# Performance work log

Measured on AMD Instinct MI355X. Metric: run time of the kernel, lower is better.

The kernel has to match this reference:

```python
import math
import jax, jax.numpy as jnp
from jax import lax
import numpy as np

D_MODEL = 1024
BATCH = 2
SEQ = 16384
DEPTH = 4

N_MEM = 256
EPS = 1e-5
N_EVEN = (DEPTH + 1) // 2
N_ODD = DEPTH // 2

SSD_HEADS = 16
SSD_HEAD_DIM = 64
SSD_INNER = SSD_HEADS * SSD_HEAD_DIM
SSD_GROUPS = 2
SSD_STATE = 64
SSD_CONV = 4
SSD_CHUNK = 128
SSD_XBC = SSD_INNER + 2 * SSD_GROUPS * SSD_STATE

GLA_HEADS = 4
GLA_KEY = D_MODEL // 2
GLA_VAL = D_MODEL
GLA_HK = GLA_KEY // GLA_HEADS
GLA_HV = GLA_VAL // GLA_HEADS
GLA_RANK = 16
GLA_TAU = 16.0
GLA_CHUNK = 64

IN_SPLITS = (SSD_INNER, SSD_XBC, SSD_HEADS, GLA_KEY, GLA_KEY, GLA_VAL, GLA_RANK, GLA_VAL)
IN_WIDTH = sum(IN_SPLITS)
MIX_WIDTH = SSD_INNER + GLA_VAL

DIFF_HEADS = 8
DIFF_HEAD_DIM = 64
DIFF_V_DIM = 2 * DIFF_HEAD_DIM
DIFF_QK = DIFF_HEADS * 2 * DIFF_HEAD_DIM
DIFF_QKV = 2 * DIFF_QK + DIFF_HEADS * DIFF_V_DIM
Q_BLOCK = 128

X_HEADS = 4
X_HEAD_DIM = D_MODEL // X_HEADS

D_FF = 4 * D_MODEL


def rmsnorm(x, w):
    xf = x.astype(jnp.float32)
    y = xf * lax.rsqrt(jnp.mean(xf * xf, axis=-1, keepdims=True) + EPS)
    return (y * w.astype(jnp.float32)).astype(x.dtype)


def causal_dwconv(x, w, b):
    k = w.shape[0]
    y = lax.conv_general_dilated(
        x, w[:, None, :].astype(x.dtype), window_strides=(1,), padding=[(k - 1, 0)],
        dimension_numbers=("NWC", "WIO", "NWC"), feature_group_count=x.shape[-1])
    return y + b.astype(x.dtype)


def to_chunks(t, size):
    b, l = t.shape[:2]
    return jnp.moveaxis(t.reshape(b, l // size, size, *t.shape[2:]), 1, 0)


def from_chunks(t):
    nc, b, q = t.shape[:3]
    return jnp.moveaxis(t, 0, 1).reshape(b, nc * q, *t.shape[3:])


def ssd_chunked(x, dt, a, bmat, cmat):
    f32 = jnp.float32
    b, l, h, p = x.shape
    g, n = bmat.shape[2:]
    e = h // g
    xdt = (x.astype(f32) * dt.astype(f32)[..., None]).reshape(b, l, g, e, p)
    loga = (dt.astype(f32) * a.astype(f32)).reshape(b, l, g, e)
    mask = jnp.tril(jnp.ones((SSD_CHUNK, SSD_CHUNK), dtype=bool))[None, :, :, None, None]

    def step(state, inp):
        xc, ac, bc, cc = inp
        cum = jnp.cumsum(ac, axis=1)
        seg = cum[:, :, None] - cum[:, None, :]
        decay = jnp.exp(jnp.where(mask, seg, -jnp.inf))
        scores = jnp.einsum("bqgn,bsgn->bqsg", cc, bc)
        y = jnp.einsum("bqsg,bqsge,bsgep->bqgep", scores, decay, xc)
        y = y + jnp.einsum("bqgn,bgepn->bqgep", cc, state) * jnp.exp(cum)[..., None]
        last = cum[:, -1]
        wts = jnp.exp(last[:, None] - cum)
        state = state * jnp.exp(last)[..., None, None] + jnp.einsum("bsge,bsgep,bsgn->bgepn", wts, xc, bc)
        return state, y

    state0 = jnp.zeros((b, g, e, p, n), f32)
    inputs = (to_chunks(xdt, SSD_CHUNK), to_chunks(loga, SSD_CHUNK),
              to_chunks(bmat.astype(f32), SSD_CHUNK), to_chunks(cmat.astype(f32), SSD_CHUNK))
    _, ys = lax.scan(step, state0, inputs)
    return from_chunks(ys).reshape(b, l, h, p).astype(x.dtype)


def gla_chunked(q, k, v, logg):
    f32 = jnp.float32
    b, l, h, dk = q.shape
    dv = v.shape[-1]
    mask = jnp.tril(jnp.ones((GLA_CHUNK, GLA_CHUNK), dtype=bool))[None, :, :, None, None]

    def step(s_state, inp):
        qc, kc, vc, gc = inp
        cum = jnp.cumsum(gc, axis=1)
        seg = cum[:, :, None] - cum[:, None, :]
        decay = jnp.exp(jnp.where(mask, seg, -jnp.inf))
        scores = jnp.einsum("bqhk,bshk,bqshk->bqsh", qc, kc, decay)
        o = jnp.einsum("bqsh,bshv->bqhv", scores, vc)
        o = o + jnp.einsum("bqhk,bhkv->bqhv", qc * jnp.exp(cum), s_state)
        last = cum[:, -1]
        s_state = s_state * jnp.exp(last)[..., None] + jnp.einsum(
            "bshk,bshv->bhkv", kc * jnp.exp(last[:, None] - cum), vc)
        return s_state, o

    s0 = jnp.zeros((b, h, dk, dv), f32)
    inputs = tuple(to_chunks(t.astype(f32), GLA_CHUNK) for t in (q, k, v, logg))
    _, os_ = lax.scan(step, s0, inputs)
    return from_chunks(os_).astype(v.dtype)


def ssd_gla_mixer(h, w_in, conv_w, conv_b, dt_bias, a_log, d_skip, ssd_norm, gla_w2, gla_b, gla_norm, w_out):
    b, l, _ = h.shape
    proj = h @ w_in
    z, xbc, dt, q, k, v, glr, r = jnp.split(proj, list(np.cumsum(IN_SPLITS)[:-1]), axis=-1)

    xbc = jax.nn.silu(causal_dwconv(xbc, conv_w, conv_b))
    xs, bm, cm = jnp.split(xbc, [SSD_INNER, SSD_INNER + SSD_GROUPS * SSD_STATE], axis=-1)
    xs = xs.reshape(b, l, SSD_HEADS, SSD_HEAD_DIM)
    bm = bm.reshape(b, l, SSD_GROUPS, SSD_STATE)
    cm = cm.reshape(b, l, SSD_GROUPS, SSD_STATE)
    dt = jax.nn.softplus((dt + dt_bias).astype(jnp.float32))
    a = -jnp.exp(a_log.astype(jnp.float32))
    y = ssd_chunked(xs, dt, a, bm, cm) + d_skip[:, None] * xs
    y = y.reshape(b, l, SSD_INNER) * jax.nn.silu(z)
    y = rmsnorm(y.reshape(b, l, SSD_GROUPS, SSD_INNER // SSD_GROUPS),
                ssd_norm.reshape(SSD_GROUPS, SSD_INNER // SSD_GROUPS)).reshape(b, l, SSD_INNER)

    q = q.reshape(b, l, GLA_HEADS, GLA_HK) * (GLA_HK ** -0.5)
    k = k.reshape(b, l, GLA_HEADS, GLA_HK)
    v = v.reshape(b, l, GLA_HEADS, GLA_HV)
    logg = jax.nn.log_sigmoid((glr @ gla_w2 + gla_b).astype(jnp.float32)) / GLA_TAU
    logg = logg.reshape(b, l, GLA_HEADS, GLA_HK)
    o = gla_chunked(q, k, v, logg)
    o = rmsnorm(o, gla_norm).reshape(b, l, GLA_VAL) * jax.nn.silu(r)

    return jnp.concatenate([y, o], axis=-1) @ w_out


def alibi_slopes(n):
    start = 2.0 ** (-8.0 / n)
    return np.array([start ** (i + 1) for i in range(n)], dtype=np.float32)


def diff_attention(h, w_qkv, lam_q1, lam_k1, lam_q2, lam_k2, subln, w_o, lambda_init):
    f32 = jnp.float32
    b, l, _ = h.shape
    qkv = h @ w_qkv
    q, k, v = jnp.split(qkv, [DIFF_QK, 2 * DIFF_QK], axis=-1)
    q = q.reshape(b, l, DIFF_HEADS, 2, DIFF_HEAD_DIM) * (DIFF_HEAD_DIM ** -0.5)
    k = k.reshape(b, l, DIFF_HEADS, 2, DIFF_HEAD_DIM)
    v = v.reshape(b, l, DIFF_HEADS, DIFF_V_DIM)
    lam = (jnp.exp(jnp.sum(lam_q1.astype(f32) * lam_k1.astype(f32)))
           - jnp.exp(jnp.sum(lam_q2.astype(f32) * lam_k2.astype(f32))) + lambda_init)
    slopes = jnp.asarray(alibi_slopes(DIFF_HEADS))[:, None, None]
    nb = l // Q_BLOCK
    qb = jnp.moveaxis(q.reshape(b, nb, Q_BLOCK, DIFF_HEADS, 2, DIFF_HEAD_DIM), 1, 0)
    kpos = jnp.arange(l)

    def block(args):
        qblk, i = args
        qpos = i * Q_BLOCK + jnp.arange(Q_BLOCK)
        dist = (qpos[:, None] - kpos[None, :]).astype(f32)
        bias = jnp.where(dist >= 0, -slopes * dist, -jnp.inf)
        s = jnp.einsum("bqhmd,bkhmd->bhmqk", qblk, k).astype(f32) + bias[None, :, None]
        p = jax.nn.softmax(s, axis=-1)
        attn = p[:, :, 0] - lam * p[:, :, 1]
        return jnp.einsum("bhqk,bkhv->bqhv", attn.astype(v.dtype), v)

    o = from_chunks(lax.map(block, (qb, jnp.arange(nb))))
    o = rmsnorm(o, subln) * (1.0 - lambda_init)
    return o.reshape(b, l, DIFF_HEADS * DIFF_V_DIM) @ w_o


def cross_attention(h, mem_n, wq, wkv, wo):
    b, l, _ = h.shape
    m = mem_n.shape[1]
    q = (h @ wq).reshape(b, l, X_HEADS, X_HEAD_DIM)
    k, v = jnp.split(mem_n @ wkv, 2, axis=-1)
    k = k.reshape(b, m, X_HEADS, X_HEAD_DIM)
    v = v.reshape(b, m, X_HEADS, X_HEAD_DIM)
    s = jnp.einsum("bqhd,bmhd->bhqm", q, k).astype(jnp.float32) * (X_HEAD_DIM ** -0.5)
    p = jax.nn.softmax(s, axis=-1)
    o = jnp.einsum("bhqm,bmhd->bqhd", p.astype(v.dtype), v)
    return o.reshape(b, l, D_MODEL) @ wo


def sq_relu_mlp(h, w1, w2):
    return jnp.square(jax.nn.relu(h @ w1)) @ w2


def setup_inputs(seed: int = 0) -> dict:
    key = jax.random.key(seed)
    ks = iter(jax.random.split(key, 40))

    def nrm(shape, scale):
        return jax.random.normal(next(ks), shape, jnp.float32) * scale

    def gain(shape):
        return 1.0 + nrm(shape, 0.02)

    x = nrm((BATCH, SEQ, D_MODEL), 1.0)
    mem = nrm((BATCH, N_MEM, D_MODEL), 1.0)
    ev_norm = gain((N_EVEN, D_MODEL))
    ev_w_in = nrm((N_EVEN, D_MODEL, IN_WIDTH), D_MODEL ** -0.5)
    ev_conv_w = nrm((N_EVEN, SSD_CONV, SSD_XBC), SSD_CONV ** -0.5)
    ev_conv_b = nrm((N_EVEN, SSD_XBC), 0.01)
    dt0 = jnp.exp(jax.random.uniform(next(ks), (N_EVEN, SSD_HEADS), jnp.float32,
                                     minval=math.log(1e-3), maxval=math.log(1e-1)))
    ev_dt_bias = dt0 + jnp.log(-jnp.expm1(-dt0))
    ev_a_log = jnp.log(jax.random.uniform(next(ks), (N_EVEN, SSD_HEADS), jnp.float32, minval=1.0, maxval=16.0))
    ev_d_skip = gain((N_EVEN, SSD_HEADS))
    ev_ssd_norm = gain((N_EVEN, SSD_INNER))
    ev_gla_w2 = nrm((N_EVEN, GLA_RANK, GLA_KEY), GLA_RANK ** -0.5)
    ev_gla_b = nrm((N_EVEN, GLA_KEY), 0.1)
    ev_gla_norm = gain((N_EVEN, GLA_HV))
    ev_w_out = nrm((N_EVEN, MIX_WIDTH, D_MODEL), MIX_WIDTH ** -0.5)
    od_norm = gain((N_ODD, D_MODEL))
    od_w_qkv = nrm((N_ODD, D_MODEL, DIFF_QKV), D_MODEL ** -0.5)
    od_lam_q1 = nrm((N_ODD, DIFF_HEAD_DIM), 0.1)
    od_lam_k1 = nrm((N_ODD, DIFF_HEAD_DIM), 0.1)
    od_lam_q2 = nrm((N_ODD, DIFF_HEAD_DIM), 0.1)
    od_lam_k2 = nrm((N_ODD, DIFF_HEAD_DIM), 0.1)
    od_subln = gain((N_ODD, DIFF_V_DIM))
    od_w_o = nrm((N_ODD, DIFF_HEADS * DIFF_V_DIM, D_MODEL), (DIFF_HEADS * DIFF_V_DIM) ** -0.5)
    xa_norm = gain((DEPTH, D_MODEL))
    xa_mem_norm = gain((DEPTH, D_MODEL))
    xa_wq = nrm((DEPTH, D_MODEL, D_MODEL), D_MODEL ** -0.5)
    xa_wkv = nrm((DEPTH, D_MODEL, 2 * D_MODEL), D_MODEL ** -0.5)
    xa_wo = nrm((DEPTH, D_MODEL, D_MODEL), D_MODEL ** -0.5)
    mlp_norm = gain((DEPTH, D_MODEL))
    mlp_w1 = nrm((DEPTH, D_MODEL, D_FF), D_MODEL ** -0.5)
# ... rest of the reference not shown
```

## Files before the change

kernel.hip:

```cpp
#include <hip/hip_runtime.h>
#include <hip/hip_cooperative_groups.h>
#include <cstdio>
#include <cstdint>
#include <cmath>
namespace cg = cooperative_groups;

namespace pg8 {
#define PG8_LAS __attribute__((address_space(3)))
typedef unsigned short bf16_t;
typedef short bf16x8 __attribute__((ext_vector_type(8)));
typedef float f32x4 __attribute__((ext_vector_type(4)));
typedef unsigned u32x4 __attribute__((ext_vector_type(4)));
constexpr int BM = 256, BK = 64, HALF = 128, HTB = HALF * BK * 2, STAGE_BYTES = 8 * HTB, NXCD = 8, WGM = 8;

__host__ __device__ __forceinline__ int lds_byte(int r, int c) { const int st = (r >> 4) * 2 + (c >> 5), rr = r & 15, cc = c & 31, ob = rr * 64 + cc * 2; return st * 1024 + (ob ^ (((ob >> 9) & 1) << 5)); }
__host__ __device__ __forceinline__ void stage_rc(int b, int& R, int& C) { const int st = b / 1024, sb = b % 1024, swz = sb ^ (((sb >> 9) & 1) << 5); R = (st >> 1) * 16 + swz / 64; C = (st & 1) * 32 + (swz % 64) / 2; }
__host__ __device__ __forceinline__ int perm32(int rho) { const int n = rho >> 4, i = rho & 15; return 8 * (i >> 2) + 4 * n + (i & 3); }

struct Unit { int pm, pn; };
struct Gemm { const bf16_t* A; const bf16_t* Bt; int M, N, K, lda, ldb; long a_pn, b_pn, b_b; int pm_per_b; };

struct StaticOrder {
    int nM, nN, nwg, G, c;
    __host__ __device__ void init(int M, int N, int G_, int c_) { nM = M / BM; nN = N / BM; nwg = nM * nN; G = G_; c = c_; }
    __host__ __device__ bool next(int i, Unit& u) const {
        const long L = (long)i * G + c; if (L >= nwg) return false;
        int wgid = (int)L; { const int q = nwg / NXCD, r = nwg % NXCD, xcd = wgid % NXCD, off = wgid / NXCD; wgid = (xcd < r ? xcd * (q + 1) : r * (q + 1) + (xcd - r) * q) + off; }
        const int nig = WGM * nN, gid = wgid / nig, fm = gid * WGM, gsz = (nM - fm) < WGM ? (nM - fm) : WGM;
        u.pm = fm + ((wgid % nig) % gsz); u.pn = (wgid % nig) / gsz; return true;
    }
    __device__ __forceinline__ void ptrs(const Unit& u, const Gemm& g, const char*& a, const char*& b) const {
        a = (const char*)(g.A + (size_t)u.pm * BM * g.lda + (size_t)u.pn * g.a_pn);
        b = (const char*)(g.Bt + (size_t)u.pn * g.b_pn + (size_t)(u.pm / g.pm_per_b) * g.b_b);
    }
    __device__ __forceinline__ void a_ready(const Unit&) const {}
    __device__ __forceinline__ void done(const Unit&) const {}
};

__device__ __forceinline__ unsigned cvt_pk_bf16(float lo, float hi) { unsigned r; asm volatile("v_cvt_pk_bf16_f32 %0, %1, %2" : "=v"(r) : "v"(lo), "v"(hi)); return r; }

struct EpiU {
    static constexpr bool PERM = true, AFTER_DRAIN = false;
    int mode;
    bf16_t* O; int ldc; int act; int scale_cols; float scale;
    float* small_out; int small_pn;
    const float* base; float* outf;
    __device__ __forceinline__ void operator()(const f32x4 (&acc)[2][2][4][2], const Unit& u, int wr, int wc, int fr, int fq) const {
        const int row0 = u.pm * BM + wr * 64 + fr; const int col0 = u.pn * BM + wc * 32 + 8 * fq;
        if (mode == 0) {
            if (small_out && u.pn == small_pn) {
                if (wc == 0) {
#pragma unroll
                    for (int ai = 0; ai < 2; ++ai)
#pragma unroll
                        for (int m = 0; m < 4; ++m) { float* p = small_out + (size_t)(row0 + ai * HALF + m * 16) * 32 + 8 * fq; *(f32x4*)p = acc[ai][0][m][0]; *(f32x4*)(p + 4) = acc[ai][0][m][1]; }
                }
                return;
            }
#pragma unroll
            for (int ai = 0; ai < 2; ++ai)
#pragma unroll
                for (int m = 0; m < 4; ++m) { bf16_t* rowp = O + (size_t)(row0 + ai * HALF + m * 16) * ldc + col0;
#pragma unroll
                    for (int bj = 0; bj < 2; ++bj) { f32x4 v0 = acc[ai][bj][m][0], v1 = acc[ai][bj][m][1];
                        if (act == 1) {
#pragma unroll
                            for (int e = 0; e < 4; ++e) { float t0 = fmaxf(v0[e], 0.f), t1 = fmaxf(v1[e], 0.f); v0[e] = t0 * t0; v1[e] = t1 * t1; } }
                        const float sc = (col0 + bj * HALF < scale_cols) ? scale : 1.f;
                        v0 = v0 * sc; v1 = v1 * sc; u32x4 w; w.x = cvt_pk_bf16(v0[0], v0[1]); w.y = cvt_pk_bf16(v0[2], v0[3]); w.z = cvt_pk_bf16(v1[0], v1[1]); w.w = cvt_pk_bf16(v1[2], v1[3]);
                        *(u32x4*)(rowp + bj * HALF) = w; } }
        } else {
#pragma unroll
            for (int ai = 0; ai < 2; ++ai)
#pragma unroll
                for (int m = 0; m < 4; ++m) { const size_t off = (size_t)(row0 + ai * HALF + m * 16) * ldc + col0;
#pragma unroll
                    for (int bj = 0; bj < 2; ++bj) { const float* bp = base + off + bj * HALF; float* op = outf + off + bj * HALF;
                        const f32x4 b0 = *(const f32x4*)bp, b1 = *(const f32x4*)(bp + 4);
                        *(f32x4*)op = b0 + acc[ai][bj][m][0]; *(f32x4*)(op + 4) = b1 + acc[ai][bj][m][1]; } }
        }
    }
};

template <class Epi, class Sched, bool ALIGN_EPI = false, bool SP2 = false>
__device__ __forceinline__ void gemm_phase(PG8_LAS unsigned char* lds, const Gemm g, const Sched& S, const Epi& E, const int tid) {
    const int wid = __builtin_amdgcn_readfirstlane(tid >> 6), lane = tid & 63, wr = wid >> 2, wc = wid & 3, fr = lane & 15, fq = lane >> 4;
    const int K = g.K, nt = K / BK;
    unsigned voffA[2], voffB[2];
#pragma unroll
    for (int i = 0; i < 2; ++i) { int R, C; stage_rc(tid * 16 + i * 8192, R, C); const int Rb = Epi::PERM ? ((R & ~31) + perm32(R & 31)) : R;
        voffA[i] = (unsigned)(R * g.lda + C) * 2u; voffB[i] = (unsigned)(Rb * g.ldb + C) * 2u; }
    const size_t kstep = (size_t)(BK * 2);
    const size_t hstepA = (size_t)HALF * g.lda * 2, hstepB = (size_t)HALF * g.ldb * 2;
    const unsigned ldsw = (unsigned)wid * 1024u;
    const int aoff = lds_byte(wr * 64 + fr, fq * 8), boff = lds_byte(wc * 32 + fr, fq * 8);
#define PG8_SA(b, h) (((b) * 2 + (h)) * HTB)
#define PG8_SB(b, h) ((4 + (b) * 2 + (h)) * HTB)
#define PG8_STAGE(bufoff, gbase, voff) do { _Pragma("unroll") for (int _i = 0; _i < 2; ++_i) \
        __builtin_amdgcn_global_load_lds((const unsigned*)((const char*)(gbase) + (voff)[_i]), (PG8_LAS unsigned*)(lds + (bufoff) + ldsw + _i * 8192), 16, 0, 0); } while (0)
#define PG8_LDA(dst, b, h) do { _Pragma("unroll") for (int m = 0; m < 4; ++m) _Pragma("unroll") for (int k = 0; k < 2; ++k) dst[m][k] = *(const PG8_LAS bf16x8*)(lds + PG8_SA(b, h) + aoff + m * 2048 + k * 1024); } while (0)
#define PG8_LDB(dst, b, h) do { _Pragma("unroll") for (int n = 0; n < 2; ++n) _Pragma("unroll") for (int k = 0; k < 2; ++k) dst[n][k] = *(const PG8_LAS bf16x8*)(lds + PG8_SB(b, h) + boff + n * 2048 + k * 1024); } while (0)
#define PG8_MMA(ai, bj, At, Bt) do { __builtin_amdgcn_s_setprio(1); _Pragma("unroll") for (int m = 0; m < 4; ++m) _Pragma("unroll") for (int n = 0; n < 2; ++n) _Pragma("unroll") for (int k = 0; k < 2; ++k) \
// ... 118 lines not shown
constexpr size_t WS_BIG = 104 * MiB, WS_VT = 376 * MiB, WS_ORAW = 441 * MiB, WS_SMALL = 505 * MiB, WS_MEMN = 509 * MiB, WS_KX = 510 * MiB, WS_VXT = 511 * MiB, WS_END = 512 * MiB;
constexpr int PROJ_LD = 4352;
constexpr int PC_Z = 0, PC_XBC = 1024, PC_Q = 2304, PC_K = 2816, PC_R = 3328;
constexpr int LDS_BYTES = 136 * 1024;
constexpr int VT_LD = T_ + 64, KT_LD = T_ + 64, QK_LD = 2048 + 64;

DI unsigned f2bf(float f) { unsigned u = __builtin_bit_cast(unsigned, f); return (u + 0x7fffu + ((u >> 16) & 1u)) >> 16; }
typedef float f32x2_t __attribute__((ext_vector_type(2))); typedef __bf16 bf16x2_t __attribute__((ext_vector_type(2)));
DI unsigned pk2(float lo, float hi) { f32x2_t v = {lo, hi}; bf16x2_t b = __builtin_convertvector(v, bf16x2_t); return __builtin_bit_cast(unsigned, b); }
DI float bf2f(unsigned h) { return __builtin_bit_cast(float, h << 16); }
DI float bflo(unsigned w) { return __builtin_bit_cast(float, w << 16); }
DI float bfhi(unsigned w) { return __builtin_bit_cast(float, w & 0xffff0000u); }
DI float wave_sum(float v) {
#pragma unroll
    for (int o = 1; o < 64; o <<= 1) v += __shfl_xor(v, o);
    return v;
}
DI float wave_max(float v) {
#pragma unroll
    for (int o = 1; o < 64; o <<= 1) v = fmaxf(v, __shfl_xor(v, o));
    return v;
}
DI float siluf(float x) { return x * __builtin_amdgcn_rcpf(1.f + __builtin_amdgcn_exp2f(-1.4426950408889634f * x)); }
DI float softplusf(float x) {
    const float e = __expf(-fabsf(x));
    const float l = (e < 0.01f) ? e * (1.f - e * (0.5f - e * (1.f / 3.f))) : __logf(1.f + e);
    return fmaxf(x, 0.f) + l;
}
DI bf16x8 lds16(ldsp p, int off) { return *(LAS bf16x8*)(p + off); }
DI s16x4 lds8(ldsp p, int off) { return *(LAS s16x4*)(p + off); }
DI bf16x8 cat8(s16x4 a, s16x4 b) { return __builtin_shufflevector(a, b, 0, 1, 2, 3, 4, 5, 6, 7); }
DI f32x4 mfma16(bf16x8 a, bf16x8 b, f32x4 c) { return __builtin_amdgcn_mfma_f32_16x16x32_bf16(a, b, c, 0, 0, 0); }
DI f32x16 mfma32(bf16x8 a, bf16x8 b, f32x16 c) { return __builtin_amdgcn_mfma_f32_32x32x16_bf16(a, b, c, 0, 0, 0); }
DI int crow(int r, int hi) { return (r & 3) + 8 * (r >> 2) + 4 * hi; }
DI float max3f(float a, float b, float c) { float r; asm("v_max3_f32 %0, %1, %2, %3" : "=v"(r) : "v"(a), "v"(b), "v"(c)); return r; }
#define LDS_FENCE() asm volatile("s_waitcnt lgkmcnt(0)" ::: "memory")

DI void rms_rows_bf16(const float* x, const float* w, bf16* out, int nrows, int gw, int NGW, int lane) {
    for (int m = 2 * gw; m < nrows; m += 2 * NGW) {
        const f32x4* xr0 = (const f32x4*)(x + (size_t)m * D_) + lane; const f32x4* xr1 = xr0 + D_ / 4;
        f32x4 v0[4], v1[4]; float s0 = 0.f, s1 = 0.f;
#pragma unroll
        for (int j = 0; j < 4; ++j) { v0[j] = xr0[64 * j]; v1[j] = xr1[64 * j]; }
#pragma unroll
        for (int j = 0; j < 4; ++j) { s0 += (v0[j].x * v0[j].x + v0[j].y * v0[j].y) + (v0[j].z * v0[j].z + v0[j].w * v0[j].w); s1 += (v1[j].x * v1[j].x + v1[j].y * v1[j].y) + (v1[j].z * v1[j].z + v1[j].w * v1[j].w); }
#pragma unroll
        for (int o = 1; o < 64; o <<= 1) { s0 += __shfl_xor(s0, o); s1 += __shfl_xor(s1, o); }
        const float r0 = rsqrtf(s0 * (1.f / D_) + EPS_), r1 = rsqrtf(s1 * (1.f / D_) + EPS_);
        u32x2* o0 = (u32x2*)(out + (size_t)m * D_) + lane; u32x2* o1 = o0 + D_ / 4;
#pragma unroll
        for (int j = 0; j < 4; ++j) { const f32x4 wv = ((const f32x4*)w)[lane + 64 * j];
            u32x2 a, b; a.x = pk2(v0[j].x * r0 * wv.x, v0[j].y * r0 * wv.y); a.y = pk2(v0[j].z * r0 * wv.z, v0[j].w * r0 * wv.w);
            b.x = pk2(v1[j].x * r1 * wv.x, v1[j].y * r1 * wv.y); b.y = pk2(v1[j].z * r1 * wv.z, v1[j].w * r1 * wv.w);
            o0[64 * j] = a; o1[64 * j] = b; }
    }
}
DI void rms_rows_f32_inplace(float* x, const float* w, int nrows, int gw, int NGW, int lane) {
    for (int m = gw; m < nrows; m += NGW) {
        f32x4* xr = (f32x4*)(x + (size_t)m * D_) + lane;
        f32x4 v[4]; float s = 0.f;
#pragma unroll
        for (int j = 0; j < 4; ++j) { v[j] = xr[64 * j]; s += (v[j].x * v[j].x + v[j].y * v[j].y) + (v[j].z * v[j].z + v[j].w * v[j].w); }
        const float rstd = rsqrtf(wave_sum(s) * (1.f / D_) + EPS_);
#pragma unroll
        for (int j = 0; j < 4; ++j) { const f32x4 wv = ((const f32x4*)w)[lane + 64 * j]; xr[64 * j] = v[j] * rstd * wv; }
    }
}

DI int map_plain(int d, int off) { return d + off; }
DI int map_win(int d) { if (d < 2304) return d; if (d < 3328) return d + 16; if (d < 4352) return d + 1056; if (d < 4368) return d - 4352 + 2304; if (d < 4384) return d; return -1; }
DI void conv_item(const float* W, int ldn, int K, bf16* WT, int nrows, int mode, int off, LAS float* scr, int item, int lane) {
    const int nblk = nrows / 32, kb = item / nblk, nb = item % nblk, k0 = 64 * kb, n0 = 32 * nb;
    const int d = n0 + (lane & 31); const int sc = mode ? map_win(d) : map_plain(d, off);
#pragma unroll 8
    for (int i = 0; i < 32; ++i) { const int kk = 2 * i + (lane >> 5); scr[kk * 33 + (lane & 31)] = sc >= 0 ? W[(size_t)(k0 + kk) * ldn + sc] : 0.f; }
    LDS_FENCE();
    const int c = lane & 7;
// ... 535 lines not shown
            bf16* qo = OUT + (size_t)(t0 + u) * 1024 + head * 128 + dv0;
            *(u32x4*)qo = oa; *(u32x4*)(qo + 8) = ob;
        }
    }
}

DI void softmax_rows256(bf16* S, int nrows, int gw, int NGW, int lane) {
    for (int r0 = gw * 4; r0 < nrows; r0 += NGW * 4) {
        u32x2 a[4];
#pragma unroll
        for (int i = 0; i < 4; ++i) a[i] = *((const u32x2*)(S + (size_t)(r0 + i) * 256) + lane);
#pragma unroll
        for (int i = 0; i < 4; ++i) {
            float v0 = bflo(a[i].x), v1 = bfhi(a[i].x), v2 = bflo(a[i].y), v3 = bfhi(a[i].y);
            const float mx = wave_max(fmaxf(fmaxf(v0, v1), fmaxf(v2, v3)));
            v0 = __expf(v0 - mx); v1 = __expf(v1 - mx); v2 = __expf(v2 - mx); v3 = __expf(v3 - mx);
            const float inv = 1.f / wave_sum((v0 + v1) + (v2 + v3));
            u32x2 o; o.x = pk2(v0 * inv, v1 * inv); o.y = pk2(v2 * inv, v3 * inv);
            *((u32x2*)(S + (size_t)(r0 + i) * 256) + lane) = o;
        }
    }
}

DI void softmax_tile256(bf16* SP, int pm, int pn, int wave, int lane) {
    bf16* base = SP + ((size_t)pm * 256 + wave * 32) * 1024 + pn * 256 + lane * 4;
    for (int r0 = 0; r0 < 32; r0 += 4) {
        u32x2 a[4];
#pragma unroll
        for (int i = 0; i < 4; ++i) a[i] = *(const u32x2*)(base + (size_t)(r0 + i) * 1024);
#pragma unroll
        for (int i = 0; i < 4; ++i) {
            float v0 = bflo(a[i].x), v1 = bfhi(a[i].x), v2 = bflo(a[i].y), v3 = bfhi(a[i].y);
            const float mx = wave_max(fmaxf(fmaxf(v0, v1), fmaxf(v2, v3)));
            v0 = __expf(v0 - mx); v1 = __expf(v1 - mx); v2 = __expf(v2 - mx); v3 = __expf(v3 - mx);
            const float inv = 1.f / wave_sum((v0 + v1) + (v2 + v3));
            u32x2 o; o.x = pk2(v0 * inv, v1 * inv); o.y = pk2(v2 * inv, v3 * inv);
            *(u32x2*)(base + (size_t)(r0 + i) * 1024) = o;
        }
    }
}

#define GAS __attribute__((address_space(1)))
#define XB_TMO      128
#define XB_XCNT(j)  (256  + 64 * (j))
#define XB_XSUB(j)  (1280 + 64 * (j))
#define XB_XGEN(j)  (2304 + 64 * (j))
#define XB_TOP      3328
#define XB_TOPGEN   3392
#define XCD_BAR_WORDS 3456
#define XB_SPIN_CAP (1u << 18)

__device__ __forceinline__ unsigned xb_ld(unsigned* p)              { return __hip_atomic_load(p, __ATOMIC_RELAXED, __HIP_MEMORY_SCOPE_AGENT); }
__device__ __forceinline__ unsigned xb_add(unsigned* p, unsigned v) { return __hip_atomic_fetch_add(p, v, __ATOMIC_RELAXED, __HIP_MEMORY_SCOPE_AGENT); }
__device__ __forceinline__ unsigned xb_xcc_id() { return (unsigned)__builtin_amdgcn_s_getreg((3 << 11) | 20) & 0xFu; }
#define XB_SPIN(cond, bar) do { unsigned _sp = 0; while (cond) { __builtin_amdgcn_s_sleep(1); \
    if ((++_sp & 255u) == 0u) { if (xb_ld(&(bar)[XB_TMO])) break; if (_sp > XB_SPIN_CAP) { atomicAdd(&(bar)[XB_TMO], 1u); break; } } } } while (0)

struct XcdBarrier {
    unsigned* bar; unsigned x;
    volatile LAS unsigned* st;
};

__device__ __forceinline__ XcdBarrier xcd_barrier_post(unsigned* bar, volatile LAS unsigned* st) {
    XcdBarrier b; b.bar = bar; b.x = xb_xcc_id(); b.st = st;
// ... 30 lines not shown
            const unsigned og = xb_add(&bar[XB_TOP], 1u);
            const unsigned tg = og / nx;
            if (og + 1u == (tg + 1u) * nx) xb_add(&bar[XB_TOPGEN], 1u);
            else XB_SPIN(xb_ld(&bar[XB_TOPGEN]) == tg, bar);
            __builtin_amdgcn_fence(__ATOMIC_ACQUIRE, "agent");
            xb_add(&bar[XB_XGEN(b.x)], 1u);
            asm volatile("s_waitcnt vmcnt(0)" ::: "memory");
        } else {
            XB_SPIN(xb_ld(&bar[XB_XGEN(b.x)]) == gen, bar);
            __builtin_amdgcn_fence(__ATOMIC_ACQUIRE, "agent");
            asm volatile("s_waitcnt vmcnt(0)" ::: "memory");
        }
    }
    __syncthreads();
}

struct Args { const float* in[31]; float* out; unsigned char* ws; float lam_init[2]; int ph_lo, ph_hi; };
constexpr int NPL = 15, NPH = 4 * NPL + 1;

DI pg8::Gemm mk_gemm(const bf16* A, const bf16* Bt, int M, int N, int K, int lda, int ldb) {
    pg8::Gemm g; g.A = A; g.Bt = Bt; g.M = M; g.N = N; g.K = K; g.lda = lda; g.ldb = ldb; g.a_pn = 0; g.b_pn = (long)256 * ldb; g.b_b = 0; g.pm_per_b = 1 << 30; return g;
}
DI pg8::EpiU mk_store(bf16* O, int ldc, int act, int scale_cols, float scale) {
    pg8::EpiU e; e.mode = 0; e.O = O; e.ldc = ldc; e.act = act; e.scale_cols = scale_cols; e.scale = scale; e.small_out = nullptr; e.small_pn = -1; e.base = nullptr; e.outf = nullptr; return e;
}
DI pg8::EpiU mk_res(const float* base, float* outf) {
    pg8::EpiU e; e.mode = 1; e.O = nullptr; e.ldc = D_; e.act = 0; e.scale_cols = 0; e.scale = 1.f; e.small_out = nullptr; e.small_pn = -1; e.base = base; e.outf = outf; return e;
}

__global__ void __launch_bounds__(512, 2) mega_fwd(Args a) {
    extern __shared__ __attribute__((aligned(16))) unsigned char lds_raw[];
    ldsp lds = (ldsp)lds_raw;
    cg::grid_group grid = cg::this_grid();
    volatile LAS unsigned* bst = (volatile LAS unsigned*)(lds + LDS_BYTES - 16);
    if (threadIdx.x < 4) bst[threadIdx.x] = 0u;
    __syncthreads();
    const XcdBarrier xbar = xcd_barrier_post((unsigned*)(a.ws + 4096), bst);
    const int G = gridDim.x, blk = blockIdx.x, NGW = G * 8;
    for (int ph = a.ph_lo; ph < a.ph_hi; ++ph) {
#define PHASE_IDS int tid = threadIdx.x; asm volatile("" : "+v"(tid)); const int lane = tid & 63, wave = __builtin_amdgcn_readfirstlane(tid >> 6), gw = blk * 8 + wave; (void)lane; (void)gw; (void)wave;
        unsigned char* ws = a.ws;
        bf16* XN = (bf16*)(ws + WS_XN); bf16* BIG = (bf16*)(ws + WS_BIG); bf16* VT = (bf16*)(ws + WS_VT); bf16* ORAW = (bf16*)(ws + WS_ORAW);
        float* SMALL = (float*)(ws + WS_SMALL); bf16* MEMN = (bf16*)(ws + WS_MEMN); bf16* KX = (bf16*)(ws + WS_KX); bf16* VXT = (bf16*)(ws + WS_VXT);
        bf16* KT = (bf16*)(ws + WS_KT); float* DG = (float*)(ws + WS_DG); bf16* TAIL = (bf16*)(ws + WS_DG + 1 * MiB);
        bf16* WA = (bf16*)(ws + WS_WA); bf16* WV = (bf16*)(ws + WS_WV); bf16* WOUT = (bf16*)(ws + WS_WOUT); bf16* WQ = (bf16*)(ws + WS_WQ); bf16* WKV = (bf16*)(ws + WS_WKV);
        bf16* WXO = (bf16*)(ws + WS_WXO); bf16* W1 = (bf16*)(ws + WS_W1); bf16* W2 = (bf16*)(ws + WS_W2);
        bf16* QX = BIG; bf16* SP = BIG + (size_t)T_ * 1024; bf16* OX = BIG + (size_t)2 * T_ * 1024;
        bf16* OATT = (bf16*)(ws + WS_BIG + 132 * MiB);

        const int layer = ph / NPL, k = ph % NPL;
        const bool even = !(layer & 1); const int li = layer >> 1;
        bool did = true; int nj = 0;
        const float* xcur = (layer == 0 && k <= 5) ? a.in[0] : a.out;
        if (ph == NPH - 1) { PHASE_IDS
            rms_rows_f32_inplace(a.out, a.in[30], T_, gw, NGW, lane);
        } else if (k == 0) { PHASE_IDS
            LAS float* scr = (LAS float*)(lds + wave * 16384);
            const float* wq = a.in[24] + (size_t)layer * 1024 * 1024; const float* wkv = a.in[25] + (size_t)layer * 1024 * 2048; const float* wxo = a.in[26] + (size_t)layer * 1024 * 1024;
            const float* w1 = a.in[28] + (size_t)layer * 1024 * 4096; const float* w2 = a.in[29] + (size_t)layer * 4096 * 1024;
            const int I_Q = 16 * 32, I_KV = 16 * 64, I_XO = 16 * 32, I_1 = 16 * 128, I_2 = 64 * 32;
            const int I_A = even ? 16 * 144 : 16 * 64, I_V = 16 * 32, I_O = even ? 32 * 32 : 16 * 32;
            const int NIT = I_Q + I_KV + I_XO + I_1 + I_2 + I_A + I_V + I_O;
            for (int it = gw; it < NIT; it += NGW) {
                int r = it;
                if (r < I_Q) { conv_item(wq, 1024, 1024, WQ, 1024, 0, 0, scr, r, lane); continue; } r -= I_Q;
                if (r < I_KV) { conv_item(wkv, 2048, 1024, WKV, 2048, 0, 0, scr, r, lane); continue; } r -= I_KV;
                if (r < I_XO) { conv_item(wxo, 1024, 1024, WXO, 1024, 0, 0, scr, r, lane); continue; } r -= I_XO;
                if (r < I_1) { conv_item(w1, 4096, 1024, W1, 4096, 0, 0, scr, r, lane); continue; } r -= I_1;
                if (r < I_2) { conv_item(w2, 1024, 4096, W2, 1024, 0, 0, scr, r, lane); continue; } r -= I_2;
                if (even) {
                    const float* win = a.in[3] + (size_t)li * 1024 * 5408; const float* wout = a.in[13] + (size_t)li * 2048 * 1024;
                    if (r < I_A) { conv_item(win, 5408, 1024, WA, 4608, 1, 0, scr, r, lane); continue; } r -= I_A;
                    if (r < I_V) { conv_item(win, 5408, 1024, WV, 1024, 0, 3344, scr, r, lane); continue; } r -= I_V;
                    conv_item(wout, 1024, 2048, WOUT, 1024, 0, 0, scr, r, lane);
                } else {
                    const float* wqkv = a.in[15] + (size_t)li * 1024 * 3072; const float* wo = a.in[21] + (size_t)li * 1024 * 1024;
                    if (r < I_A) { conv_item(wqkv, 3072, 1024, WA, 2048, 0, 0, scr, r, lane); continue; } r -= I_A;
                    if (r < I_V) { conv_item(wqkv, 3072, 1024, WV, 1024, 0, 2048, scr, r, lane); continue; } r -= I_V;
                    conv_item(wo, 1024, 1024, WOUT, 1024, 0, 0, scr, r, lane);
                }
            }
            rms_rows_bf16(xcur, (even ? a.in[2] : a.in[14]) + (size_t)li * 1024, XN, T_, gw, NGW, lane);
            rms_rows_bf16(a.in[1], a.in[23] + (size_t)layer * 1024, MEMN, 512, gw, NGW, lane);
            if (blk == 0 && tid < 64) ((float*)ws)[tid] = 0.f;
        } else if (k == 1) { nj = 4;
        } else if (k == 2) { PHASE_IDS
            if (even) { for (int u = blk; u < T_ / 128; u += G) prep_unit(u, BIG, SMALL, KT, DG, TAIL, a.in[10] + (size_t)li * 16 * 512, a.in[11] + (size_t)li * 512, a.in[6] + li * 16, a.in[7] + li * 16, a.in[4] + (size_t)li * 4 * 1280, a.in[5] + (size_t)li * 1280, lds, tid); }
            else {
                qk_norms(BIG, (float*)ws, gw, NGW, lane);
                xcd_barrier(xbar);
                {
                    const int x = blk & 7, j = blk >> 3, bb = (x >> 1) & 1, br = x & 1, grp = x >> 2;
#pragma unroll 1
                    for (int u = 0; u < 8; ++u) { const int s = u >> 1; const int head = grp ? (s == 0 ? 6 : s == 1 ? 4 : s == 2 ? 3 : 2) : (s == 0 ? 7 : s == 1 ? 5 : s == 2 ? 1 : 0);
                        attn_unit(bb, 2 * head + br, (u & 1) ? j : 63 - j, BIG, VT, OATT, (const float*)ws, lds, tid); }
                }
            }
        } else if (k == 3) { PHASE_IDS
            if (even) {
                for (int j = blk; j < 64; j += G) {
                    if (j < 32) ssd_chain(j >> 4, j & 15, BIG, SMALL, TAIL, a.in[8] + li * 16, lds, tid);
                    else { const int i2 = j - 32; gla_chain(i2 >> 4, (i2 >> 2) & 3, i2 & 3, BIG, KT, VT, DG, ORAW, lds, tid); }
                }
            } else combine_rows(OATT, XN, a.in[16] + li * 64, a.in[17] + li * 64, a.in[18] + li * 64, a.in[19] + li * 64, a.in[20] + li * 128, a.lam_init[li], gw, NGW, lane);
        } else if (k == 4) { PHASE_IDS
            if (even) gate_rows(BIG, ORAW, a.in[9] + (size_t)li * 1024, a.in[12] + (size_t)li * 256, gw, NGW, lane);
            else nj = 1;
        } else if (k == 5) { if (even) nj = 2; else did = false;
        } else if (k == 6) { PHASE_IDS rms_rows_bf16(a.out, a.in[22] + (size_t)layer * 1024, XN, T_, gw, NGW, lane);
        } else if (k == 7) { nj = 3;
        } else if (k == 8 || k == 9 || k == 10) { did = false;
        } else if (k == 12) { PHASE_IDS rms_rows_bf16(a.out, a.in[27] + (size_t)layer * 1024, XN, T_, gw, NGW, lane);
        } else nj = 1;
        for (int j = 0; j < nj; ++j) { PHASE_IDS
            pg8::Gemm g = mk_gemm(XN, WA, T_, 1024, 1024, 1024, 1024); pg8::EpiU e = mk_store(BIG, 1024, 0, 0, 1.f);
            if (k == 1) {
                if (j == 0) { if (even) { g = mk_gemm(XN, WA, T_, 4608, 1024, 1024, 1024); e = mk_store(BIG, PROJ_LD, 0, 0, 1.f); e.small_out = SMALL; e.small_pn = 17; }
                              else { g = mk_gemm(XN, WA, T_, 2048, 1024, 1024, 1024); e = mk_store(BIG, QK_LD, 0, 1024, 0.125f * 1.4426950408889634f); } }
                else if (j == 1) { g = mk_gemm(WV, XN, 1024, T_, 1024, 1024, 1024); e = mk_store(VT, VT_LD, 0, 0, 1.f); }
                else if (j == 2) { g = mk_gemm(MEMN, WKV, 512, 1024, 1024, 1024, 1024); e = mk_store(KX, 1024, 0, 0, 1.f); }
                else { g = mk_gemm(WKV + (size_t)1024 * 1024, MEMN, 1024, 512, 1024, 1024, 1024); e = mk_store(VXT, 512, 0, 0, 1.f); }
            } else if (k == 4) { g = mk_gemm(XN, WOUT, T_, 1024, 1024, 1024, 1024); e = mk_res(xcur, a.out);
            } else if (k == 5) {
                if (j == 0) { g = mk_gemm(BIG + PC_Z, WOUT, T_, 1024, 1024, PROJ_LD, 2048); e = mk_res(xcur, a.out); }
                else { g = mk_gemm(ORAW, WOUT + 1024, T_, 1024, 1024, 1024, 2048); e = mk_res(a.out, a.out); }
            } else if (k == 7) {
                if (j == 0) { g = mk_gemm(XN, WQ, T_, 1024, 1024, 1024, 1024); e = mk_store(QX, 1024, 0, 1024, 0.0625f); }
                else if (j == 1) { g = mk_gemm(QX, KX, T_, 1024, 256, 1024, 1024); g.a_pn = 256; g.b_pn = 256; g.b_b = (long)256 * 1024; g.pm_per_b = 64; e = mk_store(SP, 1024, 0, 0, 1.f); }
                else { g = mk_gemm(SP, VXT, T_, 1024, 256, 1024, 512); g.a_pn = 256; g.b_pn = (long)256 * 512; g.b_b = 256; g.pm_per_b = 64; e = mk_store(OX, 1024, 0, 0, 1.f); }
            } else if (k == 11) { g = mk_gemm(OX, WXO, T_, 1024, 1024, 1024, 1024); e = mk_res(a.out, a.out);
            } else if (k == 13) { g = mk_gemm(XN, W1, T_, 4096, 1024, 1024, 1024); e = mk_store(BIG, 4096, 1, 0, 1.f);
            } else if (k == 14) { g = mk_gemm(BIG, W2, T_, 1024, 4096, 4096, 4096); e = mk_res(a.out, a.out); }
            pg8::StaticOrder S; S.init(g.M, g.N, G, (k == 1) ? (blk + 64 * j * (j >= 2)) % G : blk);
            pg8::gemm_phase<pg8::EpiU, pg8::StaticOrder, true, true>(lds, g, S, e, tid);
            if (k == 7 && j < 2) {
                asm volatile("s_waitcnt vmcnt(0)" ::: "memory"); __syncthreads(); __builtin_amdgcn_fence(__ATOMIC_ACQUIRE, "agent");
                if (j == 1) {
                    int t2 = threadIdx.x; asm volatile("" : "+v"(t2));
                    const int lane2 = t2 & 63, wave2 = __builtin_amdgcn_readfirstlane(t2 >> 6);
                    pg8::Unit u;
                    for (int i = 0; S.next(i, u); ++i) softmax_tile256(SP, u.pm, u.pn, wave2, lane2);
                    asm volatile("s_waitcnt vmcnt(0)" ::: "memory"); __syncthreads(); __builtin_amdgcn_fence(__ATOMIC_ACQUIRE, "agent");
                }
            }
        }
        if (did && ph + 1 < a.ph_hi) { if (ph == 0) grid.sync(); else xcd_barrier(xbar); }
    }
}

extern "C" void kernel_launch(void* const* d_in, const int* in_sizes, int n_in, void* d_out, int out_size, void* d_ws, size_t ws_size, hipStream_t stream) {
    static int grid = 0;
    if (grid == 0) {
        if (n_in != 31 || out_size != T_ * D_ || ws_size < WS_END) { fprintf(stderr, "kernel_launch: unexpected problem (n_in %d out %d ws %zu)\n", n_in, out_size, ws_size); grid = -1; return; }
        int dev = 0, cus = 0, per_cu = 0;
        hipGetDevice(&dev); hipDeviceGetAttribute(&cus, hipDeviceAttributeMultiprocessorCount, dev);
        if (hipFuncSetAttribute((const void*)mega_fwd, hipFuncAttributeMaxDynamicSharedMemorySize, LDS_BYTES) != hipSuccess) { fprintf(stderr, "kernel_launch: hipFuncSetAttribute failed\n"); grid = -1; return; }
        if (hipOccupancyMaxActiveBlocksPerMultiprocessor(&per_cu, (const void*)mega_fwd, 512, LDS_BYTES) != hipSuccess || per_cu < 1) { fprintf(stderr, "kernel_launch: occupancy query says %d\n", per_cu); per_cu = 1; }
        (void)hipGetLastError();
        grid = cus;
        if (grid != 256) { fprintf(stderr, "kernel_launch: built for a 256-CU device (got %d)\n", cus); grid = -1; return; }
    }
    if (grid < 0) return;
    Args a{};
    for (int i = 0; i < 31; ++i) a.in[i] = (const float*)d_in[i];
    a.out = (float*)d_out; a.ws = (unsigned char*)d_ws;
    a.lam_init[0] = (float)(0.8 - 0.6 * exp(-0.3 * 1.0)); a.lam_init[1] = (float)(0.8 - 0.6 * exp(-0.3 * 3.0));
    a.ph_lo = 0; a.ph_hi = NPH;
// ... 13 lines not shown
```

Baseline: 9.902 ms.

## Keep residual stream in bf16 and split cross-attention into separate barrier phases

The residual stream moves from an fp32 buffer to a bf16 workspace buffer (XR). Residual GEMM epilogues read and write bf16, and RMSNorm reads bf16 rows, with the fp32 output written only at the final norm. This halves residual-stream traffic per read and write. The cross-attention QK, softmax and PV steps move from one phase with block-local syncs into separate phases 7-10, with a row-wise softmax over global barriers, and softplus is swapped for a log1p form. These add extra grid-wide barriers and lose precision in the residual accumulation across layers.

```diff
diff --git a/kernel.hip b/kernel.hip
--- a/kernel.hip
+++ b/kernel.hip
@@ -44,7 +44,7 @@
     int mode;
     bf16_t* O; int ldc; int act; int scale_cols; float scale;
     float* small_out; int small_pn;
-    const float* base; float* outf;
+    const float* base; const bf16_t* baseb; bf16_t* outb;
     __device__ __forceinline__ void operator()(const f32x4 (&acc)[2][2][4][2], const Unit& u, int wr, int wc, int fr, int fq) const {
         const int row0 = u.pm * BM + wr * 64 + fr; const int col0 = u.pn * BM + wc * 32 + 8 * fq;
         if (mode == 0) {
@@ -75,9 +75,14 @@
 #pragma unroll
                 for (int m = 0; m < 4; ++m) { const size_t off = (size_t)(row0 + ai * HALF + m * 16) * ldc + col0;
 #pragma unroll
-                    for (int bj = 0; bj < 2; ++bj) { const float* bp = base + off + bj * HALF; float* op = outf + off + bj * HALF;
-                        const f32x4 b0 = *(const f32x4*)bp, b1 = *(const f32x4*)(bp + 4);
-                        *(f32x4*)op = b0 + acc[ai][bj][m][0]; *(f32x4*)(op + 4) = b1 + acc[ai][bj][m][1]; } }
+                    for (int bj = 0; bj < 2; ++bj) { f32x4 b0, b1;
+                        if (baseb) { const u32x4 wv = *(const u32x4*)(baseb + off + bj * HALF);
+                            b0 = (f32x4){__builtin_bit_cast(float, wv.x << 16), __builtin_bit_cast(float, wv.x & 0xffff0000u), __builtin_bit_cast(float, wv.y << 16), __builtin_bit_cast(float, wv.y & 0xffff0000u)};
+                            b1 = (f32x4){__builtin_bit_cast(float, wv.z << 16), __builtin_bit_cast(float, wv.z & 0xffff0000u), __builtin_bit_cast(float, wv.w << 16), __builtin_bit_cast(float, wv.w & 0xffff0000u)}; }
+                        else { const float* bp = base + off + bj * HALF; b0 = *(const f32x4*)bp; b1 = *(const f32x4*)(bp + 4); }
+                        const f32x4 x0 = b0 + acc[ai][bj][m][0], x1 = b1 + acc[ai][bj][m][1];
+                        u32x4 w; w.x = cvt_pk_bf16(x0[0], x0[1]); w.y = cvt_pk_bf16(x0[2], x0[3]); w.z = cvt_pk_bf16(x1[0], x1[1]); w.w = cvt_pk_bf16(x1[2], x1[3]);
+                        *(u32x4*)(outb + off + bj * HALF) = w; } }
         }
     }
 };
@@ -242,11 +247,7 @@
     return v;
 }
 DI float siluf(float x) { return x * __builtin_amdgcn_rcpf(1.f + __builtin_amdgcn_exp2f(-1.4426950408889634f * x)); }
-DI float softplusf(float x) {
-    const float e = __expf(-fabsf(x));
-    const float l = (e < 0.01f) ? e * (1.f - e * (0.5f - e * (1.f / 3.f))) : __logf(1.f + e);
-    return fmaxf(x, 0.f) + l;
-}
+DI float softplusf(float x) { return x > 20.f ? x : log1pf(__expf(x)); }
 DI bf16x8 lds16(ldsp p, int off) { return *(LAS bf16x8*)(p + off); }
 DI s16x4 lds8(ldsp p, int off) { return *(LAS s16x4*)(p + off); }
 DI bf16x8 cat8(s16x4 a, s16x4 b) { return __builtin_shufflevector(a, b, 0, 1, 2, 3, 4, 5, 6, 7); }
@@ -273,6 +274,33 @@
             u32x2 a, b; a.x = pk2(v0[j].x * r0 * wv.x, v0[j].y * r0 * wv.y); a.y = pk2(v0[j].z * r0 * wv.z, v0[j].w * r0 * wv.w);
             b.x = pk2(v1[j].x * r1 * wv.x, v1[j].y * r1 * wv.y); b.y = pk2(v1[j].z * r1 * wv.z, v1[j].w * r1 * wv.w);
             o0[64 * j] = a; o1[64 * j] = b; }
+    }
+}
+template <bool TO_F32> DI void rms_rows_from_bf16(const bf16* x, const float* w, bf16* outb, float* outf, int nrows, int gw, int NGW, int lane) {
+    f32x4 wv[4];
+#pragma unroll
+    for (int j = 0; j < 4; ++j) wv[j] = ((const f32x4*)(w + lane * 16))[j];
+    for (int m = 2 * gw; m < nrows; m += 2 * NGW) {
+        u32x4 ra[2], rb[2];
+#pragma unroll
+        for (int u = 0; u < 2; ++u) { const u32x4* p = (const u32x4*)(x + (size_t)(m + u) * D_ + lane * 16); ra[u] = p[0]; rb[u] = p[1]; }
+#pragma unroll
+        for (int u = 0; u < 2; ++u) {
+            float v[16];
+            v[0] = bflo(ra[u].x); v[1] = bfhi(ra[u].x); v[2] = bflo(ra[u].y); v[3] = bfhi(ra[u].y); v[4] = bflo(ra[u].z); v[5] = bfhi(ra[u].z); v[6] = bflo(ra[u].w); v[7] = bfhi(ra[u].w);
+            v[8] = bflo(rb[u].x); v[9] = bfhi(rb[u].x); v[10] = bflo(rb[u].y); v[11] = bfhi(rb[u].y); v[12] = bflo(rb[u].z); v[13] = bfhi(rb[u].z); v[14] = bflo(rb[u].w); v[15] = bfhi(rb[u].w);
+            float s = 0.f;
+#pragma unroll
+            for (int i = 0; i < 16; ++i) s += v[i] * v[i];
+            const float r = rsqrtf(wave_sum(s) * (1.f / D_) + EPS_);
+#pragma unroll
+            for (int i = 0; i < 16; ++i) v[i] = v[i] * r * wv[i >> 2][i & 3];
+            if (TO_F32) { f32x4* o = (f32x4*)(outf + (size_t)(m + u) * D_ + lane * 16);
+#pragma unroll
+                for (int j = 0; j < 4; ++j) o[j] = (f32x4){v[4 * j], v[4 * j + 1], v[4 * j + 2], v[4 * j + 3]}; }
+            else { u32x4 a, b; a.x = pk2(v[0], v[1]); a.y = pk2(v[2], v[3]); a.z = pk2(v[4], v[5]); a.w = pk2(v[6], v[7]); b.x = pk2(v[8], v[9]); b.y = pk2(v[10], v[11]); b.z = pk2(v[12], v[13]); b.w = pk2(v[14], v[15]);
+                u32x4* o = (u32x4*)(outb + (size_t)(m + u) * D_ + lane * 16); o[0] = a; o[1] = b; }
+        }
     }
 }
 DI void rms_rows_f32_inplace(float* x, const float* w, int nrows, int gw, int NGW, int lane) {
@@ -854,24 +882,6 @@
     }
 }
 
-DI void softmax_tile256(bf16* SP, int pm, int pn, int wave, int lane) {
-    bf16* base = SP + ((size_t)pm * 256 + wave * 32) * 1024 + pn * 256 + lane * 4;
-    for (int r0 = 0; r0 < 32; r0 += 4) {
-        u32x2 a[4];
-#pragma unroll
-        for (int i = 0; i < 4; ++i) a[i] = *(const u32x2*)(base + (size_t)(r0 + i) * 1024);
-#pragma unroll
-        for (int i = 0; i < 4; ++i) {
-            float v0 = bflo(a[i].x), v1 = bfhi(a[i].x), v2 = bflo(a[i].y), v3 = bfhi(a[i].y);
-            const float mx = wave_max(fmaxf(fmaxf(v0, v1), fmaxf(v2, v3)));
-            v0 = __expf(v0 - mx); v1 = __expf(v1 - mx); v2 = __expf(v2 - mx); v3 = __expf(v3 - mx);
-            const float inv = 1.f / wave_sum((v0 + v1) + (v2 + v3));
-            u32x2 o; o.x = pk2(v0 * inv, v1 * inv); o.y = pk2(v2 * inv, v3 * inv);
-            *(u32x2*)(base + (size_t)(r0 + i) * 1024) = o;
-        }
-    }
-}
-
 #define GAS __attribute__((address_space(1)))
 #define XB_TMO      128
 #define XB_XCNT(j)  (256  + 64 * (j))
@@ -948,10 +958,10 @@
     pg8::Gemm g; g.A = A; g.Bt = Bt; g.M = M; g.N = N; g.K = K; g.lda = lda; g.ldb = ldb; g.a_pn = 0; g.b_pn = (long)256 * ldb; g.b_b = 0; g.pm_per_b = 1 << 30; return g;
 }
 DI pg8::EpiU mk_store(bf16* O, int ldc, int act, int scale_cols, float scale) {
-    pg8::EpiU e; e.mode = 0; e.O = O; e.ldc = ldc; e.act = act; e.scale_cols = scale_cols; e.scale = scale; e.small_out = nullptr; e.small_pn = -1; e.base = nullptr; e.outf = nullptr; return e;
-}
-DI pg8::EpiU mk_res(const float* base, float* outf) {
-    pg8::EpiU e; e.mode = 1; e.O = nullptr; e.ldc = D_; e.act = 0; e.scale_cols = 0; e.scale = 1.f; e.small_out = nullptr; e.small_pn = -1; e.base = base; e.outf = outf; return e;
+    pg8::EpiU e; e.mode = 0; e.O = O; e.ldc = ldc; e.act = act; e.scale_cols = scale_cols; e.scale = scale; e.small_out = nullptr; e.small_pn = -1; e.base = nullptr; e.baseb = nullptr; e.outb = nullptr; return e;
+}
+DI pg8::EpiU mk_res(const float* base, const bf16* baseb, bf16* outb) {
+    pg8::EpiU e; e.mode = 1; e.O = nullptr; e.ldc = D_; e.act = 0; e.scale_cols = 0; e.scale = 1.f; e.small_out = nullptr; e.small_pn = -1; e.base = base; e.baseb = baseb; e.outb = outb; return e;
 }
 
 __global__ void __launch_bounds__(512, 2) mega_fwd(Args a) {
@@ -964,9 +974,10 @@
     const XcdBarrier xbar = xcd_barrier_post((unsigned*)(a.ws + 4096), bst);
     const int G = gridDim.x, blk = blockIdx.x, NGW = G * 8;
     for (int ph = a.ph_lo; ph < a.ph_hi; ++ph) {
-#define PHASE_IDS int tid = threadIdx.x; asm volatile("" : "+v"(tid)); const int lane = tid & 63, wave = __builtin_amdgcn_readfirstlane(tid >> 6), gw = blk * 8 + wave; (void)lane; (void)gw; (void)wave;
+        int tid = threadIdx.x; asm volatile("" : "+v"(tid));
+        const int lane = tid & 63, wave = __builtin_amdgcn_readfirstlane(tid >> 6), gw = blk * 8 + wave;
         unsigned char* ws = a.ws;
-        bf16* XN = (bf16*)(ws + WS_XN); bf16* BIG = (bf16*)(ws + WS_BIG); bf16* VT = (bf16*)(ws + WS_VT); bf16* ORAW = (bf16*)(ws + WS_ORAW);
+        bf16* XN = (bf16*)(ws + WS_XN); bf16* BIG = (bf16*)(ws + WS_BIG); bf16* VT = (bf16*)(ws + WS_VT); bf16* ORAW = (bf16*)a.out; bf16* XR = (bf16*)(ws + WS_ORAW);
         float* SMALL = (float*)(ws + WS_SMALL); bf16* MEMN = (bf16*)(ws + WS_MEMN); bf16* KX = (bf16*)(ws + WS_KX); bf16* VXT = (bf16*)(ws + WS_VXT);
         bf16* KT = (bf16*)(ws + WS_KT); float* DG = (float*)(ws + WS_DG); bf16* TAIL = (bf16*)(ws + WS_DG + 1 * MiB);
         bf16* WA = (bf16*)(ws + WS_WA); bf16* WV = (bf16*)(ws + WS_WV); bf16* WOUT = (bf16*)(ws + WS_WOUT); bf16* WQ = (bf16*)(ws + WS_WQ); bf16* WKV = (bf16*)(ws + WS_WKV);
@@ -977,10 +988,10 @@
         const int layer = ph / NPL, k = ph % NPL;
         const bool even = !(layer & 1); const int li = layer >> 1;
         bool did = true; int nj = 0;
-        const float* xcur = (layer == 0 && k <= 5) ? a.in[0] : a.out;
-        if (ph == NPH - 1) { PHASE_IDS
-            rms_rows_f32_inplace(a.out, a.in[30], T_, gw, NGW, lane);
-        } else if (k == 0) { PHASE_IDS
+        const bool x_in = (layer == 0 && k <= 5);
+        if (ph == NPH - 1) {
+            rms_rows_from_bf16<true>(XR, a.in[30], nullptr, a.out, T_, gw, NGW, lane);
+        } else if (k == 0) {
             LAS float* scr = (LAS float*)(lds + wave * 16384);
             const float* wq = a.in[24] + (size_t)layer * 1024 * 1024; const float* wkv = a.in[25] + (size_t)layer * 1024 * 2048; const float* wxo = a.in[26] + (size_t)layer * 1024 * 1024;
             const float* w1 = a.in[28] + (size_t)layer * 1024 * 4096; const float* w2 = a.in[29] + (size_t)layer * 4096 * 1024;
@@ -1006,11 +1017,12 @@
                     conv_item(wo, 1024, 1024, WOUT, 1024, 0, 0, scr, r, lane);
                 }
             }
-            rms_rows_bf16(xcur, (even ? a.in[2] : a.in[14]) + (size_t)li * 1024, XN, T_, gw, NGW, lane);
+            if (x_in) rms_rows_bf16(a.in[0], a.in[2], XN, T_, gw, NGW, lane);
+            else rms_rows_from_bf16<false>(XR, (even ? a.in[2] : a.in[14]) + (size_t)li * 1024, XN, nullptr, T_, gw, NGW, lane);
             rms_rows_bf16(a.in[1], a.in[23] + (size_t)layer * 1024, MEMN, 512, gw, NGW, lane);
             if (blk == 0 && tid < 64) ((float*)ws)[tid] = 0.f;
         } else if (k == 1) { nj = 4;
-        } else if (k == 2) { PHASE_IDS
+        } else if (k == 2) {
             if (even) { for (int u = blk; u < T_ / 128; u += G) prep_unit(u, BIG, SMALL, KT, DG, TAIL, a.in[10] + (size_t)li * 16 * 512, a.in[11] + (size_t)li * 512, a.in[6] + li * 16, a.in[7] + li * 16, a.in[4] + (size_t)li * 4 * 1280, a.in[5] + (size_t)li * 1280, lds, tid); }
             else {
                 qk_norms(BIG, (float*)ws, gw, NGW, lane);
@@ -1022,23 +1034,22 @@
                         attn_unit(bb, 2 * head + br, (u & 1) ? j : 63 - j, BIG, VT, OATT, (const float*)ws, lds, tid); }
                 }
             }
-        } else if (k == 3) { PHASE_IDS
+        } else if (k == 3) {
             if (even) {
                 for (int j = blk; j < 64; j += G) {
                     if (j < 32) ssd_chain(j >> 4, j & 15, BIG, SMALL, TAIL, a.in[8] + li * 16, lds, tid);
                     else { const int i2 = j - 32; gla_chain(i2 >> 4, (i2 >> 2) & 3, i2 & 3, BIG, KT, VT, DG, ORAW, lds, tid); }
                 }
             } else combine_rows(OATT, XN, a.in[16] + li * 64, a.in[17] + li * 64, a.in[18] + li * 64, a.in[19] + li * 64, a.in[20] + li * 128, a.lam_init[li], gw, NGW, lane);
-        } else if (k == 4) { PHASE_IDS
+        } else if (k == 4) {
             if (even) gate_rows(BIG, ORAW, a.in[9] + (size_t)li * 1024, a.in[12] + (size_t)li * 256, gw, NGW, lane);
             else nj = 1;
         } else if (k == 5) { if (even) nj = 2; else did = false;
-        } else if (k == 6) { PHASE_IDS rms_rows_bf16(a.out, a.in[22] + (size_t)layer * 1024, XN, T_, gw, NGW, lane);
-        } else if (k == 7) { nj = 3;
-        } else if (k == 8 || k == 9 || k == 10) { did = false;
-        } else if (k == 12) { PHASE_IDS rms_rows_bf16(a.out, a.in[27] + (size_t)layer * 1024, XN, T_, gw, NGW, lane);
+        } else if (k == 6) { rms_rows_from_bf16<false>(XR, a.in[22] + (size_t)layer * 1024, XN, nullptr, T_, gw, NGW, lane);
+        } else if (k == 9) { softmax_rows256(SP, T_ * 4, gw, NGW, lane);
+        } else if (k == 12) { rms_rows_from_bf16<false>(XR, a.in[27] + (size_t)layer * 1024, XN, nullptr, T_, gw, NGW, lane);
         } else nj = 1;
-        for (int j = 0; j < nj; ++j) { PHASE_IDS
+        for (int j = 0; j < nj; ++j) {
             pg8::Gemm g = mk_gemm(XN, WA, T_, 1024, 1024, 1024, 1024); pg8::EpiU e = mk_store(BIG, 1024, 0, 0, 1.f);
             if (k == 1) {
                 if (j == 0) { if (even) { g = mk_gemm(XN, WA, T_, 4608, 1024, 1024, 1024); e = mk_store(BIG, PROJ_LD, 0, 0, 1.f); e.small_out = SMALL; e.small_pn = 17; }
@@ -1046,29 +1057,18 @@
                 else if (j == 1) { g = mk_gemm(WV, XN, 1024, T_, 1024, 1024, 1024); e = mk_store(VT, VT_LD, 0, 0, 1.f); }
                 else if (j == 2) { g = mk_gemm(MEMN, WKV, 512, 1024, 1024, 1024, 1024); e = mk_store(KX, 1024, 0, 0, 1.f); }
                 else { g = mk_gemm(WKV + (size_t)1024 * 1024, MEMN, 1024, 512, 1024, 1024, 1024); e = mk_store(VXT, 512, 0, 0, 1.f); }
-            } else if (k == 4) { g = mk_gemm(XN, WOUT, T_, 1024, 1024, 1024, 1024); e = mk_res(xcur, a.out);
+            } else if (k == 4) { g = mk_gemm(XN, WOUT, T_, 1024, 1024, 1024, 1024); e = mk_res(nullptr, XR, XR);
             } else if (k == 5) {
-                if (j == 0) { g = mk_gemm(BIG + PC_Z, WOUT, T_, 1024, 1024, PROJ_LD, 2048); e = mk_res(xcur, a.out); }
-                else { g = mk_gemm(ORAW, WOUT + 1024, T_, 1024, 1024, 1024, 2048); e = mk_res(a.out, a.out); }
-            } else if (k == 7) {
-                if (j == 0) { g = mk_gemm(XN, WQ, T_, 1024, 1024, 1024, 1024); e = mk_store(QX, 1024, 0, 1024, 0.0625f); }
-                else if (j == 1) { g = mk_gemm(QX, KX, T_, 1024, 256, 1024, 1024); g.a_pn = 256; g.b_pn = 256; g.b_b = (long)256 * 1024; g.pm_per_b = 64; e = mk_store(SP, 1024, 0, 0, 1.f); }
-                else { g = mk_gemm(SP, VXT, T_, 1024, 256, 1024, 512); g.a_pn = 256; g.b_pn = (long)256 * 512; g.b_b = 256; g.pm_per_b = 64; e = mk_store(OX, 1024, 0, 0, 1.f); }
-            } else if (k == 11) { g = mk_gemm(OX, WXO, T_, 1024, 1024, 1024, 1024); e = mk_res(a.out, a.out);
+                if (j == 0) { g = mk_gemm(BIG + PC_Z, WOUT, T_, 1024, 1024, PROJ_LD, 2048); e = x_in ? mk_res(a.in[0], nullptr, XR) : mk_res(nullptr, XR, XR); }
+                else { g = mk_gemm(ORAW, WOUT + 1024, T_, 1024, 1024, 1024, 2048); e = mk_res(nullptr, XR, XR); }
+            } else if (k == 7) { g = mk_gemm(XN, WQ, T_, 1024, 1024, 1024, 1024); e = mk_store(QX, 1024, 0, 1024, 0.0625f);
+            } else if (k == 8) { g = mk_gemm(QX, KX, T_, 1024, 256, 1024, 1024); g.a_pn = 256; g.b_pn = 256; g.b_b = (long)256 * 1024; g.pm_per_b = 64; e = mk_store(SP, 1024, 0, 0, 1.f);
+            } else if (k == 10) { g = mk_gemm(SP, VXT, T_, 1024, 256, 1024, 512); g.a_pn = 256; g.b_pn = (long)256 * 512; g.b_b = 256; g.pm_per_b = 64; e = mk_store(OX, 1024, 0, 0, 1.f);
+            } else if (k == 11) { g = mk_gemm(OX, WXO, T_, 1024, 1024, 1024, 1024); e = mk_res(nullptr, XR, XR);
             } else if (k == 13) { g = mk_gemm(XN, W1, T_, 4096, 1024, 1024, 1024); e = mk_store(BIG, 4096, 1, 0, 1.f);
-            } else if (k == 14) { g = mk_gemm(BIG, W2, T_, 1024, 4096, 4096, 4096); e = mk_res(a.out, a.out); }
-            pg8::StaticOrder S; S.init(g.M, g.N, G, (k == 1) ? (blk + 64 * j * (j >= 2)) % G : blk);
+            } else if (k == 14) { g = mk_gemm(BIG, W2, T_, 1024, 4096, 4096, 4096); e = mk_res(nullptr, XR, XR); }
+            pg8::StaticOrder S; S.init(g.M, g.N, G, (blk + 64 * j * (j >= 2)) % G);
             pg8::gemm_phase<pg8::EpiU, pg8::StaticOrder, true, true>(lds, g, S, e, tid);
-            if (k == 7 && j < 2) {
-                asm volatile("s_waitcnt vmcnt(0)" ::: "memory"); __syncthreads(); __builtin_amdgcn_fence(__ATOMIC_ACQUIRE, "agent");
-                if (j == 1) {
-                    int t2 = threadIdx.x; asm volatile("" : "+v"(t2));
-                    const int lane2 = t2 & 63, wave2 = __builtin_amdgcn_readfirstlane(t2 >> 6);
-                    pg8::Unit u;
-                    for (int i = 0; S.next(i, u); ++i) softmax_tile256(SP, u.pm, u.pn, wave2, lane2);
-                    asm volatile("s_waitcnt vmcnt(0)" ::: "memory"); __syncthreads(); __builtin_amdgcn_fence(__ATOMIC_ACQUIRE, "agent");
-                }
-            }
         }
         if (did && ph + 1 < a.ph_hi) { if (ph == 0) grid.sync(); else xcd_barrier(xbar); }
     }
```

Result: faster. 9.465 ms (-4.4%).
